# Kernel tuning notes

Measured on AMD Instinct MI355X. Metric: run time of the kernel, lower is better.

Reference implementation:

```python
import math
import numpy as np
import jax
import jax.numpy as jnp
from jax import lax

D_MODEL = 2048
BATCH = 4
SEQ = 2048
DEPTH = 2
DEC_BATCH = 1
DEC_SEQ = 16384

LRU_WIDTH = D_MODEL // 2
LRU_BLOCKS = 16
LRU_BLOCK_W = LRU_WIDTH // LRU_BLOCKS
LRU_CONV_W = 4
LRU_C = 8.0
S5_WIDTH = D_MODEL // 2
S5_GROUP_CH = 16
S5_GROUPS = S5_WIDTH // S5_GROUP_CH
S5_STATE = 64
HEAD_DIM = 64
ATT_GROUPS = ((128, 1), (512, 4), (2048, 16))
N_ATT_GROUPS = 3
ATT_WIDTH = 3 * D_MODEL // 4
ATT_HEADS = ATT_WIDTH // HEAD_DIM
HEADS_PER_GROUP = ATT_HEADS // N_ATT_GROUPS
ATT_OUT = HEADS_PER_GROUP * HEAD_DIM
Q_BLOCK = 128
REL_BUCKETS = 32
REL_MAX_DIST = 1024
D_FF = 11 * D_MODEL // 4
N_NORMS = 6
N_IN = 2 * LRU_WIDTH + S5_WIDTH + 3 * ATT_WIDTH + 3 * D_MODEL
RMS_EPS = 1e-6
NEG_INF = -1e30


def _t5_buckets(rel):
    half = REL_BUCKETS // 2
    max_exact = half // 2
    sign = (rel > 0).astype(np.int32) * half
    n = np.abs(rel)
    large = max_exact + (np.log(np.maximum(n, 1) / max_exact)
                         / np.log(REL_MAX_DIST / max_exact) * (half - max_exact)).astype(np.int32)
    large = np.minimum(large, half - 1)
    return sign + np.where(n < max_exact, n, large)


def _rmsnorm(x, g):
    x32 = x.astype(jnp.float32)
    y = x32 * lax.rsqrt(jnp.mean(x32 * x32, axis=-1, keepdims=True) + RMS_EPS)
    return (y * g.astype(jnp.float32)).astype(x.dtype)


def _swiglu(h, w1, w3, w2):
    return (jax.nn.silu(h @ w1) * (h @ w3)) @ w2


def _centred_dwconv(x, w, b):
    T = x.shape[1]
    left = LRU_CONV_W // 2
    xp = jnp.pad(x, ((0, 0), (left, LRU_CONV_W - 1 - left), (0, 0)))
    y = b
    for kk in range(LRU_CONV_W):
        y = y + xp[:, kk:kk + T] * w[kk]
    return y


def _linear_combine(e1, e2):
    a1, b1 = e1
    a2, b2 = e2
    return a1 * a2, a2 * b1 + b2


def _complex_combine(e1, e2):
    ar1, ai1, br1, bi1 = e1
    ar2, ai2, br2, bi2 = e2
    return (ar2 * ar1 - ai2 * ai1, ar2 * ai1 + ai2 * ar1,
            ar2 * br1 - ai2 * bi1 + br2, ar2 * bi1 + ai2 * br1 + bi2)


def _rglru_direction(xc, wa, ba, wx, bx, lam, reverse):
    B, T, W = xc.shape
    xb = xc.reshape(B, T, LRU_BLOCKS, LRU_BLOCK_W)
    r = jax.nn.sigmoid(jnp.einsum('btni,nij->btnj', xb, wa).reshape(B, T, W) + ba)
    i = jax.nn.sigmoid(jnp.einsum('btni,nij->btnj', xb, wx).reshape(B, T, W) + bx)
    log_a = -LRU_C * r * jax.nn.softplus(-lam.astype(jnp.float32))
    a = jnp.exp(log_a)
    b = jnp.sqrt(-jnp.expm1(2.0 * log_a)) * (i * xc)
    _, h = lax.associative_scan(_linear_combine, (a, b), axis=1, reverse=reverse)
    return h


def _s5_direction(u, lam_re, lam_im, log_dt, b_re, b_im, c_re, c_im, reverse):
    B, T, _ = u.shape
    lr = lam_re.astype(jnp.float32)
    li = lam_im.astype(jnp.float32)
    dt = jnp.exp(log_dt.astype(jnp.float32))[:, None]
    mag = jnp.exp(lr * dt)
    ar = mag * jnp.cos(li * dt)
    ai = mag * jnp.sin(li * dt)
    den = lr * lr + li * li
    cr = ((ar - 1.0) * lr + ai * li) / den
    ci = (ai * lr - (ar - 1.0) * li) / den
    bbr = cr[..., None] * b_re - ci[..., None] * b_im
    bbi = cr[..., None] * b_im + ci[..., None] * b_re
    ug = u.reshape(B, T, S5_GROUPS, S5_GROUP_CH)
    bur = jnp.einsum('btgc,gpc->btgp', ug, bbr)
    bui = jnp.einsum('btgc,gpc->btgp', ug, bbi)
    arb = jnp.broadcast_to(ar, bur.shape)
    aib = jnp.broadcast_to(ai, bur.shape)
    _, _, xr, xi = lax.associative_scan(_complex_combine, (arb, aib, bur, bui), axis=1, reverse=reverse)
    y = jnp.einsum('btgp,gcp->btgc', xr, c_re) - jnp.einsum('btgp,gcp->btgc', xi, c_im)
    return y.reshape(B, T, S5_WIDTH)


def _dilated_attention(q, k, v, rel_bias):
    B, T, H, Dh = q.shape
    n_blk = T // Q_BLOCK
    q = q * (HEAD_DIM ** -0.5)
    specs = []
    for g, (window, dil) in enumerate(ATT_GROUPS):
        n_side = (window // 2) // dil
        offs = dil * np.arange(-n_side, n_side + 1)
        hs = slice(g * HEADS_PER_GROUP, (g + 1) * HEADS_PER_GROUP)
        bias = rel_bias[_t5_buckets(offs)][:, hs].T.astype(jnp.float32)
        specs.append((offs, bias, q[:, :, hs], k[:, :, hs], v[:, :, hs]))

    def block(i):
        pos = i * Q_BLOCK + jnp.arange(Q_BLOCK)
        outs, lses = [], []
        for offs, bias, qg, kg, vg in specs:
            idx = pos[:, None] + offs[None, :]
            valid = (idx >= 0) & (idx < T)
            idx = jnp.clip(idx, 0, T - 1)
            qb = lax.dynamic_slice_in_dim(qg, i * Q_BLOCK, Q_BLOCK, axis=1)
            kb = jnp.take(kg, idx, axis=1)
            vb = jnp.take(vg, idx, axis=1)
            s = jnp.einsum('bqhd,bqjhd->bhqj', qb, kb).astype(jnp.float32) + bias[None, :, None, :]
            s = jnp.where(valid[None, None], s, NEG_INF)
            lse = jax.nn.logsumexp(s, axis=-1)
            p = jnp.exp(s - lse[..., None])
            outs.append(jnp.einsum('bhqj,bqjhd->bqhd', p, vb.astype(jnp.float32)))
            lses.append(lse)
        wts = jnp.transpose(jax.nn.softmax(jnp.stack(lses, axis=-1), axis=-1), (0, 2, 1, 3))
        o = jnp.sum(jnp.stack(outs, axis=-1) * wts[..., None, :], axis=-1)
        return o.reshape(B, Q_BLOCK, ATT_OUT).astype(q.dtype)

    y = lax.map(block, jnp.arange(n_blk))
    return jnp.transpose(y, (1, 0, 2, 3)).reshape(B, T, ATT_OUT)


def _mixer(h, w_in, conv_w, conv_b, lru_wa, lru_ba, lru_wx, lru_bx, lru_L,
           lam_re, lam_im, log_dt, b_re, b_im, c_re, c_im, s5_d, glu_w, glu_b,
           w_br_lru, w_br_s5, w_br_att, w_out, rel_bias):
    B, T, _ = h.shape
    z = h @ w_in
    cuts = np.cumsum([LRU_WIDTH, LRU_WIDTH, S5_WIDTH, ATT_WIDTH, ATT_WIDTH, ATT_WIDTH, D_MODEL, D_MODEL])
    xl, gl, u, q, k, v, ga, gb, gc = jnp.split(z, [int(c) for c in cuts], axis=-1)
    xc = _centred_dwconv(xl, conv_w, conv_b).astype(jnp.float32)
    y_lru = (_rglru_direction(xc, lru_wa[0], lru_ba[0], lru_wx[0], lru_bx[0], lru_L[0], False)
             + _rglru_direction(xc, lru_wa[1], lru_ba[1], lru_wx[1], lru_bx[1], lru_L[1], True))
    y_lru = y_lru.astype(h.dtype) * jax.nn.gelu(gl)
    u32 = u.astype(jnp.float32)
    y = (_s5_direction(u32, lam_re[0], lam_im[0], log_dt[0], b_re[0], b_im[0], c_re[0], c_im[0], False)
         + _s5_direction(u32, lam_re[1], lam_im[1], log_dt[1], b_re[1], b_im[1], c_re[1], c_im[1], True)
         + s5_d * u32)
    y1 = jax.nn.gelu(y)
    y_s5 = (y1 * jax.nn.sigmoid(y1 @ glu_w + glu_b)).astype(h.dtype)
    y_att = _dilated_attention(q.reshape(B, T, ATT_HEADS, HEAD_DIM), k.reshape(B, T, ATT_HEADS, HEAD_DIM),
                               v.reshape(B, T, ATT_HEADS, HEAD_DIM), rel_bias)
    m = (jax.nn.sigmoid(ga) * (y_lru @ w_br_lru)
         + jax.nn.sigmoid(gb) * (y_s5 @ w_br_s5)
         + jax.nn.sigmoid(gc) * (y_att @ w_br_att))
    return m @ w_out


def _trunk(x, params):
    (norm_g, w_in, lru_conv_w, lru_conv_b, lru_wa, lru_ba, lru_wx, lru_bx, lru_L,
     s5_lam_re, s5_lam_im, s5_log_dt, s5_b_re, s5_b_im, s5_c_re, s5_c_im, s5_d, s5_glu_w, s5_glu_b,
     rel_bias, w_br_lru, w_br_s5, w_br_att, w_out, ffn_w1, ffn_w3, ffn_w2) = params
    for l in range(DEPTH):
        g = norm_g[l]
        h = _rmsnorm(x, g[0])
        x = x + 0.5 * _rmsnorm(_swiglu(h, ffn_w1[l, 0], ffn_w3[l, 0], ffn_w2[l, 0]), g[1])
        h = _rmsnorm(x, g[2])
        mix = _mixer(h, w_in[l], lru_conv_w[l], lru_conv_b[l], lru_wa[l], lru_ba[l], lru_wx[l], lru_bx[l], lru_L[l],
                     s5_lam_re[l], s5_lam_im[l], s5_log_dt[l], s5_b_re[l], s5_b_im[l], s5_c_re[l], s5_c_im[l],
                     s5_d[l], s5_glu_w[l], s5_glu_b[l], w_br_lru[l], w_br_s5[l], w_br_att[l], w_out[l], rel_bias)
        x = x + _rmsnorm(mix, g[3])
        h = _rmsnorm(x, g[4])
        x = x + 0.5 * _rmsnorm(_swiglu(h, ffn_w1[l, 1], ffn_w3[l, 1], ffn_w2[l, 1]), g[5])
    return x


def setup_inputs(seed: int = 0) -> dict:
    key = jax.random.key(seed)
    ks = jax.random.split(key, 32)
    f32 = jnp.float32
    L, D = DEPTH, D_MODEL

    def nrm(k, shape, scale):
        return jax.random.normal(k, shape, f32) * scale

    x_prompt = nrm(ks[0], (BATCH, SEQ, D), 1.0)
    x_sample = nrm(ks[1], (DEC_BATCH, DEC_SEQ, D), 1.0)
    norm_g = 1.0 + nrm(ks[2], (L, N_NORMS, D), 0.02)
    w_in = nrm(ks[3], (L, D, N_IN), D ** -0.5)
    lru_conv_w = nrm(ks[4], (L, LRU_CONV_W, LRU_WIDTH), LRU_CONV_W ** -0.5)
    lru_conv_b = nrm(ks[5], (L, LRU_WIDTH), 0.01)
    lru_wa = nrm(ks[6], (L, 2, LRU_BLOCKS, LRU_BLOCK_W, LRU_BLOCK_W), LRU_BLOCK_W ** -0.5)
    lru_ba = nrm(ks[7], (L, 2, LRU_WIDTH), 0.01)
    lru_wx = nrm(ks[8], (L, 2, LRU_BLOCKS, LRU_BLOCK_W, LRU_BLOCK_W), LRU_BLOCK_W ** -0.5)
    lru_bx = nrm(ks[9], (L, 2, LRU_WIDTH), 0.01)
    a_init = jax.random.uniform(ks[10], (L, 2, LRU_WIDTH), f32, 0.9, 0.999) ** (1.0 / LRU_C)
    lru_L = jnp.log(a_init) - jnp.log1p(-a_init)
    n_idx = jnp.arange(S5_STATE, dtype=f32)
    s5_lam_re = -0.5 + nrm(ks[11], (L, 2, S5_GROUPS, S5_STATE), 0.02)
    s5_lam_im = jnp.pi * n_idx + nrm(ks[12], (L, 2, S5_GROUPS, S5_STATE), 0.02)
    s5_log_dt = jax.random.uniform(ks[13], (L, 2, S5_GROUPS), f32, math.log(1e-3), math.log(1e-1))
    s5_b_re = nrm(ks[14], (L, 2, S5_GROUPS, S5_STATE, S5_GROUP_CH), (2 * S5_GROUP_CH) ** -0.5)
    s5_b_im = nrm(ks[15], (L, 2, S5_GROUPS, S5_STATE, S5_GROUP_CH), (2 * S5_GROUP_CH) ** -0.5)
    s5_c_re = nrm(ks[16], (L, 2, S5_GROUPS, S5_GROUP_CH, S5_STATE), 0.5)
    s5_c_im = nrm(ks[17], (L, 2, S5_GROUPS, S5_GROUP_CH, S5_STATE), 0.5)
    s5_d = nrm(ks[18], (L, S5_WIDTH), 1.0)
    s5_glu_w = nrm(ks[19], (L, S5_WIDTH, S5_WIDTH), S5_WIDTH ** -0.5)
    s5_glu_b = nrm(ks[20], (L, S5_WIDTH), 0.01)
    rel_bias = nrm(ks[21], (REL_BUCKETS, ATT_HEADS), 0.5)
# ... rest of the reference not shown
```

## Files before the change

### kernel.hip

```cpp
#include <hip/hip_runtime.h>
#include <hip/hip_cooperative_groups.h>
#include <cstdio>
namespace cg = cooperative_groups;

#ifndef PROBE2
#define PROBE2 0
#endif
#define PREP(bit) for (int _r = 0; _r < (((PROBE2 >> (bit)) & 1) ? 2 : 1); ++_r)
#ifndef ONE_LAUNCH
#define ONE_LAUNCH 1
#endif

#define LAS __attribute__((address_space(3)))
typedef unsigned short bf16_t;
typedef short bf16x8 __attribute__((ext_vector_type(8)));
typedef float f32x4 __attribute__((ext_vector_type(4)));
typedef unsigned u32x4 __attribute__((ext_vector_type(4)));
typedef unsigned u32x2 __attribute__((ext_vector_type(2)));

constexpr int DM = 2048, MT = 24576, DFF = 5632, NSUB = MT / 16, NCHK = MT / 64;
constexpr float RMS_EPS = 1e-6f;
constexpr int LDS_BYTES = 147456;
constexpr int LDX = 2048 + 64;

constexpr size_t MiB = (size_t)1 << 20;
constexpr size_t SM_G = 0, SM_Y = 8 * MiB, SM_APOW = 24 * MiB, SM_BBAR = 26 * MiB, SM_KD = 27 * MiB, SM_LWT = 29 * MiB,
                 SM_SA = 30 * MiB, SM_SH = 33 * MiB, SM_CIN = 36 * MiB, SM_LSE = 39 * MiB, SM_RS = 41 * MiB + 512 * 1024, SM_BAR = 41 * MiB + 768 * 1024;
constexpr size_t WS_W = 42 * MiB, WS_H = 122 * MiB, WS_BIG = 222 * MiB, WS_END = 918 * MiB;
constexpr size_t B_XL = WS_BIG, B_GL = WS_BIG + 48 * MiB, B_A2 = WS_BIG + 96 * MiB, B_Q = WS_BIG + 192 * MiB, B_K = WS_BIG + 264 * MiB,
                 B_V = WS_BIG + 336 * MiB, B_GA = WS_BIG + 408 * MiB, B_GB = WS_BIG + 504 * MiB, B_GC = WS_BIG + 600 * MiB;
constexpr size_t B_HID = WS_BIG, B_Y = B_GA, B_Y1 = B_K, B_YATT = B_K + 48 * MiB, B_M = B_A2;
constexpr size_t O_S = 0, O_YS5 = 96 * MiB;
constexpr size_t W_13 = 0, W_2 = (size_t)11264 * LDX;
constexpr size_t W_IN = 0, W_GLU = (size_t)13824 * LDX, W_BRL = W_GLU + 1048576, W_BRS = W_BRL + 2097152, W_BRA = W_BRS + 2097152, W_OUT = W_BRA + 1048576;

struct Params { const float* in[29]; float* out; unsigned char* ws; int ph_lo, ph_hi; };

__device__ const unsigned char BUCKET[3][132] = {
 {11,11,11,11,11,11,11,11,11,11,11,11,11,11,11,10,10,10,10,10,10,10,10,10,10,10,10,10,10,10,10,10,10,10,10,10,10,10,9,9,9,9,9,9,9,9,9,9,9,9,8,8,8,8,8,8,8,7,6,5,4,3,2,1,0,17,18,19,20,21,22,23,24,24,24,24,24,24,24,25,25,25,25,25,25,25,25,25,25,25,25,26,26,26,26,26,26,26,26,26,26,26,26,26,26,26,26,26,26,26,26,26,26,26,27,27,27,27,27,27,27,27,27,27,27,27,27,27,27,0,0,0},
 {13,13,13,13,13,13,13,13,13,13,13,13,13,13,13,13,13,13,13,13,13,13,13,12,12,12,12,12,12,12,12,12,12,12,12,12,12,12,12,12,12,12,11,11,11,11,11,11,11,11,11,11,10,10,10,10,10,10,9,9,9,8,8,4,0,20,24,24,25,25,25,26,26,26,26,26,26,27,27,27,27,27,27,27,27,27,27,28,28,28,28,28,28,28,28,28,28,28,28,28,28,28,28,28,28,28,29,29,29,29,29,29,29,29,29,29,29,29,29,29,29,29,29,29,29,29,29,29,29,0,0,0},
 {15,15,15,15,15,15,15,15,15,15,15,15,15,15,15,15,15,15,15,15,15,15,15,15,15,15,15,15,15,15,14,14,14,14,14,14,14,14,14,14,14,14,14,14,14,13,13,13,13,13,13,13,13,13,12,12,12,12,12,11,11,10,10,9,0,25,26,26,27,27,28,28,28,28,28,29,29,29,29,29,29,29,29,29,30,30,30,30,30,30,30,30,30,30,30,30,30,30,30,31,31,31,31,31,31,31,31,31,31,31,31,31,31,31,31,31,31,31,31,31,31,31,31,31,31,31,31,31,31,0,0,0}};

__device__ __forceinline__ unsigned cvt_pk_bf16(float lo, float hi) { unsigned r; asm("v_cvt_pk_bf16_f32 %0, %1, %2" : "=v"(r) : "v"(lo), "v"(hi)); return r; }
__device__ __forceinline__ bf16_t f2bf(float f) { return (bf16_t)(cvt_pk_bf16(f, 0.f) & 0xffffu); }
__device__ __forceinline__ float bf2f(bf16_t b) { return __uint_as_float(((unsigned)b) << 16); }
__device__ __forceinline__ float bflo(unsigned w) { return __uint_as_float(w << 16); }
__device__ __forceinline__ float bfhi(unsigned w) { return __uint_as_float(w & 0xffff0000u); }
__device__ __forceinline__ float sigm(float x) { return __builtin_amdgcn_rcpf(1.0f + __expf(-x)); }
__device__ __forceinline__ float silu(float x) { return x * sigm(x); }
__device__ __forceinline__ float gelu_t(float x) { return x * sigm(1.5957691216057308f * (x + 0.044715f * x * x * x)); }
__device__ __forceinline__ float wave_sum(float v) {
#pragma unroll
    for (int o = 32; o >= 1; o >>= 1) v += __shfl_xor(v, o);
    return v;
}

__device__ __forceinline__ int ltid() { int t = threadIdx.x; asm volatile("" : "+v"(t)); return t; }
__device__ __forceinline__ int lbid() { int b = blockIdx.x; asm volatile("" : "+s"(b)); return b; }

typedef float f32x2 __attribute__((ext_vector_type(2)));
__device__ __forceinline__ f32x2 exp2_2(f32x2 v) { f32x2 r; r.x = __builtin_amdgcn_exp2f(v.x); r.y = __builtin_amdgcn_exp2f(v.y); return r; }
__device__ __forceinline__ f32x2 rcp_2(f32x2 v) { f32x2 r; r.x = __builtin_amdgcn_rcpf(v.x); r.y = __builtin_amdgcn_rcpf(v.y); return r; }
__device__ __forceinline__ f32x2 swiglu2(f32x2 a, f32x2 b, float rn, float r2) { const f32x2 q = rcp_2(exp2_2(a * rn) + 1.0f); return (a * b) * (q * r2); }
__device__ __forceinline__ f32x2 gelu2(f32x2 v) { const f32x2 z = v * ((v * v) * (-0.10294324f) + (-2.3022082f)); return v * rcp_2(exp2_2(z) + 1.0f); }
__device__ __forceinline__ f32x2 sigm2(f32x2 a, float rn) { return rcp_2(exp2_2(a * rn) + 1.0f); }

constexpr int BM = 256, BK = 64, HALF = 128, HTB = HALF * BK * 2, NXCD = 8, WGM = 8;
__device__ __forceinline__ int lds_byte(int r, int c) { const int st = (r >> 4) * 2 + (c >> 5), rr = r & 15, cc = c & 31, ob = rr * 64 + cc * 2; return st * 1024 + (ob ^ (((ob >> 9) & 1) << 5)); }
__device__ __forceinline__ void stage_rc(int b, int& R, int& C) { const int st = b / 1024, sb = b % 1024, swz = sb ^ (((sb >> 9) & 1) << 5); R = (st >> 1) * 16 + swz / 64; C = (st & 1) * 32 + (swz % 64) / 2; }
__device__ __forceinline__ int perm32(int rho) { const int n = rho >> 4, i = rho & 15; return 8 * (i >> 2) + 4 * n + (i & 3); }

struct Unit { int pm, pn, b; };
struct Gemm { const bf16_t* A; const bf16_t* Bt; int lda, ldb, K, nM, nN, nb; size_t sA, sB; };
struct Order {
    int nM, nN, nwg, tot, G, c, nb;
    __device__ void init(const Gemm& g, int G_, int c_) { nM = g.nM; nN = g.nN; nwg = nM * nN; nb = g.nb; tot = nwg * nb; G = G_; c = c_; }
    __device__ bool next(int i, Unit& u) const {
        const long L = (long)i * G + c; if (L >= tot) return false;
        if (nb > 1) { const int b = (int)(L / nwg), rem = (int)(L % nwg); u.b = b; u.pm = rem % nM; u.pn = rem / nM; return true; }
        int wgid = (int)L; { const int q = nwg / NXCD, r = nwg % NXCD, xcd = wgid % NXCD, off = wgid / NXCD; wgid = (xcd < r ? xcd * (q + 1) : r * (q + 1) + (xcd - r) * q) + off; }
        const int nig = WGM * nN, gid = wgid / nig, fm = gid * WGM, gsz = (nM - fm) < WGM ? (nM - fm) : WGM;
        u.pm = fm + ((wgid % nig) % gsz); u.pn = (wgid % nig) / gsz; u.b = 0; return true;
    }
};

template <class Epi>
__device__ __forceinline__ void gemm_phase(LAS unsigned char* lds, const Gemm g, const Epi& E) {
    Order S; S.init(g, (int)gridDim.x, lbid());
    const int tid = ltid(), wid = __builtin_amdgcn_readfirstlane(tid >> 6), lane = tid & 63, wr = wid >> 2, wc = wid & 3, fr = lane & 15, fq = lane >> 4;
    const int K = g.K, nt = K / BK;
    unsigned voffA[2], voffB[2];
#pragma unroll
    for (int i = 0; i < 2; ++i) { int R, C; stage_rc(tid * 16 + i * 8192, R, C); const int Rb = Epi::PERM ? ((R & ~31) + perm32(R & 31)) : R;
        voffA[i] = (unsigned)(R * g.lda + C) * 2u; voffB[i] = (unsigned)(Rb * g.ldb + C) * 2u; }
    const size_t kstep = (size_t)(BK * 2);
    const size_t hstepA = (size_t)HALF * g.lda * 2, hstepB = (size_t)HALF * g.ldb * 2;
    const size_t tstepA = 2 * hstepA, tstepB = 2 * hstepB;
    const unsigned ldsw = (unsigned)wid * 1024u;
    const int aoff = lds_byte(wr * 64 + fr, fq * 8), boff = lds_byte(wc * 32 + fr, fq * 8);
#define PG8_SA(b, h) (((b) * 2 + (h)) * HTB)
#define PG8_SB(b, h) ((4 + (b) * 2 + (h)) * HTB)
#define PG8_STAGE(bufoff, gbase, voff) do { _Pragma("unroll") for (int _i = 0; _i < 2; ++_i) \
        __builtin_amdgcn_global_load_lds((const unsigned*)((const char*)(gbase) + (voff)[_i]), (LAS unsigned*)(lds + (bufoff) + ldsw + _i * 8192), 16, 0, 0); } while (0)
#define PG8_LDA(dst, b, h) do { _Pragma("unroll") for (int m = 0; m < 4; ++m) _Pragma("unroll") for (int k = 0; k < 2; ++k) dst[m][k] = *(const LAS bf16x8*)(lds + PG8_SA(b, h) + aoff + m * 2048 + k * 1024); } while (0)
#define PG8_LDB(dst, b, h) do { _Pragma("unroll") for (int n = 0; n < 2; ++n) _Pragma("unroll") for (int k = 0; k < 2; ++k) dst[n][k] = *(const LAS bf16x8*)(lds + PG8_SB(b, h) + boff + n * 2048 + k * 1024); } while (0)
#define PG8_MMA(ai, bj, At, Bt) do { __builtin_amdgcn_s_setprio(1); _Pragma("unroll") for (int m = 0; m < 4; ++m) _Pragma("unroll") for (int n = 0; n < 2; ++n) _Pragma("unroll") for (int k = 0; k < 2; ++k) \
        acc[ai][bj][m][n] = __builtin_amdgcn_mfma_f32_16x16x32_bf16(Bt[n][k], At[m][k], acc[ai][bj][m][n], 0, 0, 0); __builtin_amdgcn_s_setprio(0); } while (0)
#define PG8_WAIT_V(n) asm volatile("s_waitcnt vmcnt(" #n ")" ::: "memory")
#define PG8_WAIT_L(n) asm volatile("s_waitcnt lgkmcnt(" #n ")" ::: "memory")
#define PG8_BAR __builtin_amdgcn_s_barrier()
#define PG8_SCHED __builtin_amdgcn_sched_barrier(0)
    Unit cur, nxt; int ui = 0;
    if (!S.next(0, cur)) return;
    f32x4 acc[2][2][4][2];
#pragma unroll
    for (int a = 0; a < 2; ++a)
#pragma unroll
        for (int b = 0; b < 2; ++b)
#pragma unroll
            for (int m = 0; m < 4; ++m)
#pragma unroll
                for (int n = 0; n < 2; ++n) acc[a][b][m][n] = (f32x4){0.f, 0.f, 0.f, 0.f};
    bf16x8 At[4][2], B0[2][2], B1[2][2];
    const char* cA = (const char*)(g.A + (size_t)cur.b * g.sA) + (size_t)cur.pm * tstepA; const char* cB = (const char*)(g.Bt + (size_t)cur.b * g.sB) + (size_t)cur.pn * tstepB;
    float pre[8];
    E.prefetch(pre, cur, wr, fr);
    PG8_STAGE(PG8_SB(0, 0), cB, voffB); PG8_STAGE(PG8_SA(0, 0), cA, voffA); PG8_STAGE(PG8_SB(0, 1), cB + hstepB, voffB); PG8_STAGE(PG8_SA(0, 1), cA + hstepA, voffA);
    if (wr == 1) PG8_BAR;
    PG8_WAIT_V(4); PG8_BAR;
    PG8_STAGE(PG8_SB(1, 0), cB + kstep, voffB); PG8_STAGE(PG8_SA(1, 0), cA + kstep, voffA); PG8_STAGE(PG8_SB(1, 1), cB + hstepB + kstep, voffB);
    PG8_WAIT_V(6); PG8_BAR;
    for (;;) {
        const bool has_next = S.next(ui + 1, nxt);
        const char* nA = has_next ? (const char*)(g.A + (size_t)nxt.b * g.sA) + (size_t)nxt.pm * tstepA : cA; const char* nB = has_next ? (const char*)(g.Bt + (size_t)nxt.b * g.sB) + (size_t)nxt.pn * tstepB : cB;
        for (int t = 0; t < nt; t += 2) {
            const bool last = (t == nt - 2);
            const char* a1 = cA + (size_t)(t + 1) * kstep;
            const char* a2 = last ? nA : cA + (size_t)(t + 2) * kstep; const char* b2 = last ? nB : cB + (size_t)(t + 2) * kstep;
            const char* a3 = a2 + kstep; const char* b3 = b2 + kstep;
            PG8_LDB(B0, 0, 0); PG8_SCHED; PG8_LDA(At, 0, 0); PG8_STAGE(PG8_SA(1, 1), a1 + hstepA, voffA);
            PG8_WAIT_L(8); PG8_BAR; PG8_WAIT_L(0); PG8_MMA(0, 0, At, B0); PG8_BAR; PG8_SCHED;
            PG8_LDB(B1, 0, 1); PG8_STAGE(PG8_SB(0, 0), b2, voffB);
            PG8_BAR; PG8_WAIT_L(0); PG8_MMA(0, 1, At, B1); PG8_BAR;
            PG8_LDA(At, 0, 1); PG8_STAGE(PG8_SA(0, 0), a2, voffA);
            PG8_BAR; PG8_WAIT_L(0); PG8_MMA(1, 0, At, B0); PG8_BAR; PG8_SCHED;
            PG8_STAGE(PG8_SB(0, 1), b2 + hstepB, voffB);
            PG8_WAIT_V(6); PG8_BAR; PG8_MMA(1, 1, At, B1); PG8_BAR;
            PG8_LDB(B0, 1, 0); PG8_SCHED; PG8_LDA(At, 1, 0); PG8_STAGE(PG8_SA(0, 1), a2 + hstepA, voffA);
            PG8_WAIT_L(8); PG8_BAR; PG8_WAIT_L(0); PG8_MMA(0, 0, At, B0); PG8_BAR; PG8_SCHED;
            PG8_LDB(B1, 1, 1); PG8_STAGE(PG8_SB(1, 0), b3, voffB);
            PG8_BAR; PG8_WAIT_L(0); PG8_MMA(0, 1, At, B1); PG8_BAR;
            PG8_LDA(At, 1, 1); PG8_STAGE(PG8_SA(1, 0), a3, voffA);
            PG8_BAR; PG8_WAIT_L(0); PG8_MMA(1, 0, At, B0); PG8_BAR; PG8_SCHED;
            PG8_STAGE(PG8_SB(1, 1), b3 + hstepB, voffB);
            PG8_WAIT_V(6); PG8_BAR; PG8_MMA(1, 1, At, B1); PG8_BAR;
        }
        E(acc, cur, wr, wc, fr, fq, pre);
        if (!has_next) break;
#pragma unroll
        for (int a = 0; a < 2; ++a)
#pragma unroll
            for (int b = 0; b < 2; ++b)
#pragma unroll
                for (int m = 0; m < 4; ++m)
#pragma unroll
                    for (int n = 0; n < 2; ++n) acc[a][b][m][n] = (f32x4){0.f, 0.f, 0.f, 0.f};
        cur = nxt; cA = nA; cB = nB; ++ui;
        E.prefetch(pre, cur, wr, fr);
    }
    PG8_WAIT_V(0);
    if (wr == 0) PG8_BAR;
    PG8_BAR;
#undef PG8_SA
#undef PG8_SB
#undef PG8_STAGE
#undef PG8_LDA
#undef PG8_LDB
#undef PG8_MMA
#undef PG8_WAIT_V
#undef PG8_WAIT_L
#undef PG8_BAR
#undef PG8_SCHED
}

#define GAS __attribute__((address_space(1)))
__device__ __forceinline__ u32x4 gld16(const void* p) { return *(const GAS u32x4*)(unsigned long long)p; }
__device__ __forceinline__ void gst16(void* p, u32x4 v) { *(GAS u32x4*)(unsigned long long)p = v; }
__device__ __forceinline__ void gst16nt(void* p, u32x4 v) { __builtin_nontemporal_store(v, (GAS u32x4*)(unsigned long long)p); }
typedef const f32x4 (&AccRef)[2][2][4][2];
__device__ __forceinline__ u32x4 pack8(f32x4 v0, f32x4 v1) { u32x4 w; w.x = cvt_pk_bf16(v0[0], v0[1]); w.y = cvt_pk_bf16(v0[2], v0[3]); w.z = cvt_pk_bf16(v1[0], v1[1]); w.w = cvt_pk_bf16(v1[2], v1[3]); return w; }
__device__ __forceinline__ void unpack8(u32x4 w, f32x4& v0, f32x4& v1) { v0 = (f32x4){bflo(w.x), bfhi(w.x), bflo(w.y), bfhi(w.y)}; v1 = (f32x4){bflo(w.z), bfhi(w.z), bflo(w.w), bfhi(w.w)}; }

struct EpiSwiglu {
    static constexpr bool PERM = true; bf16_t* O; const float* rs;
    __device__ __forceinline__ void prefetch(float (&pre)[8], const Unit& u, int wr, int fr) const {
#pragma unroll
        for (int i = 0; i < 8; ++i) pre[i] = rs[u.pm * BM + wr * 64 + fr + (i >> 2) * HALF + (i & 3) * 16]; }
    __device__ __forceinline__ void operator()(AccRef acc, const Unit& u, int wr, int wc, int fr, int fq, const float (&pre)[8]) const {
        const int row0 = u.pm * BM + wr * 64 + fr, col = u.pn * 128 + wc * 32 + 8 * fq;
#pragma unroll
        for (int ai = 0; ai < 2; ++ai)
#pragma unroll
            for (int m = 0; m < 4; ++m) {
                f32x4 v0, v1; const float r = pre[ai * 4 + m], rn = r * -1.4426950408889634f, r2 = r * r;
                { const f32x4 a0 = acc[ai][0][m][0], a1 = acc[ai][0][m][1], b0 = acc[ai][1][m][0], b1 = acc[ai][1][m][1];
                  const f32x2 o0 = swiglu2((f32x2){a0[0], a0[1]}, (f32x2){b0[0], b0[1]}, rn, r2), o1 = swiglu2((f32x2){a0[2], a0[3]}, (f32x2){b0[2], b0[3]}, rn, r2);
                  const f32x2 o2 = swiglu2((f32x2){a1[0], a1[1]}, (f32x2){b1[0], b1[1]}, rn, r2), o3 = swiglu2((f32x2){a1[2], a1[3]}, (f32x2){b1[2], b1[3]}, rn, r2);
                  v0 = (f32x4){o0.x, o0.y, o1.x, o1.y}; v1 = (f32x4){o2.x, o2.y, o3.x, o3.y}; }
                gst16nt(O + (size_t)(row0 + ai * HALF + m * 16) * DFF + col, pack8(v0, v1));
            }
    }
};
struct EpiBf16 {
    static constexpr bool PERM = true; bf16_t* O; int ldc;
    __device__ __forceinline__ void prefetch(float (&pre)[8], const Unit&, int, int) const {
#pragma unroll
        for (int i = 0; i < 8; ++i) pre[i] = 0.f; }
    __device__ __forceinline__ void operator()(AccRef acc, const Unit& u, int wr, int wc, int fr, int fq, const float (&pre)[8]) const {
        const int row0 = u.pm * BM + wr * 64 + fr, col0 = u.pn * BM + wc * 32 + 8 * fq;
#pragma unroll
        for (int ai = 0; ai < 2; ++ai)
#pragma unroll
            for (int m = 0; m < 4; ++m)
#pragma unroll
                for (int bj = 0; bj < 2; ++bj)
                    gst16(O + (size_t)(row0 + ai * HALF + m * 16) * ldc + col0 + bj * HALF, pack8(acc[ai][bj][m][0], acc[ai][bj][m][1]));
    }
};
struct EpiWin {
    static constexpr bool PERM = true; unsigned char* ws; const float* rs;
    __device__ __forceinline__ void prefetch(float (&pre)[8], const Unit& u, int wr, int fr) const {
#pragma unroll
        for (int i = 0; i < 8; ++i) pre[i] = rs[u.pm * BM + wr * 64 + fr + (i >> 2) * HALF + (i & 3) * 16]; }
    __device__ __forceinline__ void operator()(AccRef acc, const Unit& u, int wr, int wc, int fr, int fq, const float (&pre)[8]) const {
        const int pn = u.pn; int act, ld, cb; size_t base;
        if (pn < 4) { act = 0; ld = 1024; cb = pn * 256; base = B_XL; }
        else if (pn < 8) { act = 1; ld = 1024; cb = (pn - 4) * 256; base = B_GL; }
        else if (pn < 12) { act = 2; ld = 0; cb = (pn - 8) * 256; base = B_A2; }
        else if (pn < 18) { act = 3; ld = 1536; cb = (pn - 12) * 256; base = B_Q; }
        else if (pn < 24) { act = 0; ld = 1536; cb = (pn - 18) * 256; base = B_K; }
        else if (pn < 30) { act = 0; ld = 1536; cb = (pn - 24) * 256; base = B_V; }
        else if (pn < 38) { act = 4; ld = 2048; cb = (pn - 30) * 256; base = B_GA; }
        else if (pn < 46) { act = 4; ld = 2048; cb = (pn - 38) * 256; base = B_GB; }
        else { act = 4; ld = 2048; cb = (pn - 46) * 256; base = B_GC; }
        bf16_t* O = (bf16_t*)(ws + base);
        const int row0 = u.pm * BM + wr * 64 + fr, col0 = cb + wc * 32 + 8 * fq;
#pragma unroll
        for (int ai = 0; ai < 2; ++ai)
#pragma unroll
            for (int m = 0; m < 4; ++m)
#pragma unroll
                for (int bj = 0; bj < 2; ++bj) {
                    const int row = row0 + ai * HALF + m * 16, col = col0 + bj * HALF;
                    const float r = pre[ai * 4 + m]; f32x4 v0 = acc[ai][bj][m][0], v1 = acc[ai][bj][m][1];
                    if (act == 1) { v0 *= r; v1 *= r;
                        const f32x2 o0 = gelu2((f32x2){v0[0], v0[1]}), o1 = gelu2((f32x2){v0[2], v0[3]}), o2 = gelu2((f32x2){v1[0], v1[1]}), o3 = gelu2((f32x2){v1[2], v1[3]});
                        v0 = (f32x4){o0.x, o0.y, o1.x, o1.y}; v1 = (f32x4){o2.x, o2.y, o3.x, o3.y}; }
                    else if (act == 4) { const float rn = r * -1.4426950408889634f;
                        const f32x2 o0 = sigm2((f32x2){v0[0], v0[1]}, rn), o1 = sigm2((f32x2){v0[2], v0[3]}, rn), o2 = sigm2((f32x2){v1[0], v1[1]}, rn), o3 = sigm2((f32x2){v1[2], v1[3]}, rn);
                        v0 = (f32x4){o0.x, o0.y, o1.x, o1.y}; v1 = (f32x4){o2.x, o2.y, o3.x, o3.y}; }
                    else { const float rr = act == 3 ? r * 0.125f : r; v0 *= rr; v1 *= rr; }
                    size_t off;
                    if (act == 2) off = ((size_t)(col >> 4) * NSUB + (row >> 4)) * 512 + (row & 15) * 16 + (col & 15);
                    else off = (size_t)row * ld + col;
                    gst16nt(O + off, pack8(v0, v1));
                }
    }
};
struct EpiS {
    static constexpr bool PERM = false; float* S;
    __device__ __forceinline__ void prefetch(float (&pre)[8], const Unit&, int, int) const {
#pragma unroll
        for (int i = 0; i < 8; ++i) pre[i] = 0.f; }
    __device__ __forceinline__ void operator()(AccRef acc, const Unit& u, int wr, int wc, int fr, int fq, const float (&pre)[8]) const {
        const int row0 = u.pm * BM + wr * 64 + fr, col0 = wc * 32 + 4 * fq;
        float* base = S + (size_t)u.b * NSUB * 256;
#pragma unroll
        for (int ai = 0; ai < 2; ++ai)
#pragma unroll
            for (int m = 0; m < 4; ++m)
#pragma unroll
                for (int bj = 0; bj < 2; ++bj)
#pragma unroll
                    for (int n = 0; n < 2; ++n)
                        *(f32x4*)(base + (size_t)(row0 + ai * HALF + m * 16) * 256 + col0 + bj * HALF + n * 16) = acc[ai][bj][m][n];
    }
};
struct EpiY {
    static constexpr bool PERM = true; bf16_t* Y1;
    __device__ __forceinline__ void prefetch(float (&pre)[8], const Unit&, int, int) const {
#pragma unroll
        for (int i = 0; i < 8; ++i) pre[i] = 0.f; }
    __device__ __forceinline__ void operator()(AccRef acc, const Unit& u, int wr, int wc, int fr, int fq, const float (&pre)[8]) const {
        const int row0 = u.pm * BM + wr * 64 + fr, n0 = wc * 32 + 8 * fq;
#pragma unroll
        for (int ai = 0; ai < 2; ++ai)
#pragma unroll
            for (int m = 0; m < 4; ++m)
#pragma unroll
                for (int bj = 0; bj < 2; ++bj) {
                    const int j = row0 + ai * HALF + m * 16, nn = n0 + bj * HALF, tok = j * 16 + (nn >> 4);
                    f32x4 v0 = acc[ai][bj][m][0], v1 = acc[ai][bj][m][1];
#pragma unroll
                    for (int q = 0; q < 4; ++q) { v0[q] = gelu_t(v0[q]); v1[q] = gelu_t(v1[q]); }
                    gst16(Y1 + (size_t)tok * 1024 + u.b * 16 + (nn & 15), pack8(v0, v1));
                }
    }
};
struct EpiGlu {
    static constexpr bool PERM = true; const bf16_t* Y1; bf16_t* O; const float* bias;
    __device__ __forceinline__ void prefetch(float (&pre)[8], const Unit&, int, int) const {
#pragma unroll
        for (int i = 0; i < 8; ++i) pre[i] = 0.f; }
    __device__ __forceinline__ void operator()(AccRef acc, const Unit& u, int wr, int wc, int fr, int fq, const float (&pre)[8]) const {
        const int row0 = u.pm * BM + wr * 64 + fr, col0 = u.pn * BM + wc * 32 + 8 * fq;
        f32x4 bv[2][2];
#pragma unroll
        for (int bj = 0; bj < 2; ++bj) { bv[bj][0] = *(const GAS f32x4*)(unsigned long long)(bias + col0 + bj * HALF); bv[bj][1] = *(const GAS f32x4*)(unsigned long long)(bias + col0 + bj * HALF + 4); }
#pragma unroll
        for (int ai = 0; ai < 2; ++ai) {
// ... 383 lines not shown
        for (int i = 0; i < 5; ++i) { const int e = tid + 512 * i, kk = e >> 3, c8 = e & 7;
            if (e < 2176) {
                if (kk < 256) *(u32x4*)(Ks + kk * 72 + c8 * 8) = kreg[i];
#pragma unroll
                for (int j = 0; j < 8; ++j) Vt[(c8 * 8 + j) * 320 + (kk ^ (c8 << 3))] = (bf16_t)((vreg[i][j >> 1] >> ((j & 1) * 16)) & 0xffffu); } }
        const bf16x8 aq0 = q0r, aq1 = q1r;
        __syncthreads();
        if (it + G_ < total) ATT_LOAD(it + G_);
        asm volatile("" ::: "memory");
        const float* bs = BT + G.hd * 132;
        f32x4 s[9];
#pragma unroll
        for (int kt = 0; kt < 9; ++kt) { const bf16_t* kr = Ks + (16 * w + 16 * kt + fr) * 72 + fq * 8;
            f32x4 a = (f32x4){0.f, 0.f, 0.f, 0.f};
            a = __builtin_amdgcn_mfma_f32_16x16x32_bf16(aq0, *(const bf16x8*)kr, a, 0, 0, 0);
            a = __builtin_amdgcn_mfma_f32_16x16x32_bf16(aq1, *(const bf16x8*)(kr + 32), a, 0, 0, 0); s[kt] = a; }
        float mx[4], ls[4];
#pragma unroll
        for (int i = 0; i < 4; ++i) { const int qi = fq * 4 + i; float m = -3.0e38f;
#pragma unroll
            for (int kt = 0; kt < 9; ++kt) { const int rel = 16 * kt + fr - 64 - qi, klat = G.q0 - 64 + 16 * w + 16 * kt + fr;
                const bool ok = rel >= -64 && rel <= 64 && klat >= 0 && klat < G.n_lat; const int bi = min(max(rel + 64, 0), 128);
                const float v = ok ? s[kt][i] + bs[bi] : -1.0e30f; s[kt][i] = v; m = fmaxf(m, v); }
            m = fmaxf(m, __shfl_xor(m, 1)); m = fmaxf(m, __shfl_xor(m, 2)); m = fmaxf(m, __shfl_xor(m, 4)); m = fmaxf(m, __shfl_xor(m, 8));
            float sum = 0.f;
#pragma unroll
            for (int kt = 0; kt < 9; ++kt) { const float pv = __expf(s[kt][i] - m); s[kt][i] = pv; sum += pv; }
            sum += __shfl_xor(sum, 1); sum += __shfl_xor(sum, 2); sum += __shfl_xor(sum, 4); sum += __shfl_xor(sum, 8);
            mx[i] = m; ls[i] = sum; }
        bf16_t* Pw = Ps + w * 16 * 168;
#pragma unroll
        for (int i = 0; i < 4; ++i) {
#pragma unroll
            for (int kt = 0; kt < 9; ++kt) Pw[(fq * 4 + i) * 168 + 16 * kt + fr] = f2bf(s[kt][i]);
            Pw[(fq * 4 + i) * 168 + 144 + fr] = 0; }
        __syncthreads();
        f32x4 o[4];
#pragma unroll
        for (int nt = 0; nt < 4; ++nt) o[nt] = (f32x4){0.f, 0.f, 0.f, 0.f};
#pragma unroll
        for (int ks = 0; ks < 5; ++ks) { const bf16x8 ap = *(const bf16x8*)(Pw + fr * 168 + ks * 32 + fq * 8);
#pragma unroll
            for (int nt = 0; nt < 4; ++nt) { const int dim = nt * 16 + fr; o[nt] = __builtin_amdgcn_mfma_f32_16x16x32_bf16(ap, *(const bf16x8*)(Vt + dim * 320 + ((16 * w + ks * 32 + fq * 8) ^ ((dim >> 3) << 3))), o[nt], 0, 0, 0); } }
        __syncthreads();
#pragma unroll
        for (int i = 0; i < 4; ++i) { const float inv = 1.0f / ls[i];
#pragma unroll
            for (int nt = 0; nt < 4; ++nt) Pw[(fq * 4 + i) * 168 + nt * 16 + fr] = f2bf(o[nt][i] * inv);
            if (fr == 0) LSE[(size_t)(G.seq_start + G.r + G.dil * (G.q0 + 16 * w + fq * 4 + i)) * 24 + G.hd] = mx[i] + __logf(ls[i]); }
        __syncthreads();
#pragma unroll
        for (int h = 0; h < 2; ++h) { const int c = lane + 64 * h, row = c >> 3, c8 = c & 7;
            *(u32x4*)(Qb + (size_t)(G.seq_start + G.r + G.dil * (G.q0 + 16 * w + row)) * 1536 + G.hd * 64 + c8 * 8) = *(const u32x4*)(Pw + row * 168 + c8 * 8); }
        __syncthreads();
    }
#undef ATT_LOAD
}
__device__ void attn_combine(const Params& p) {
    const bf16_t* Ab = (const bf16_t*)(p.ws + B_Q); const float* LSE = (const float*)(p.ws + SM_LSE); bf16_t* YA = (bf16_t*)(p.ws + B_YATT);
    for (int e = lbid() * 512 + ltid(); e < MT * 64; e += gridDim.x * 512) {
        const int tok = e >> 6, h = (e >> 3) & 7, c8 = e & 7;
        const float l0 = LSE[(size_t)tok * 24 + h], l1 = LSE[(size_t)tok * 24 + 8 + h], l2 = LSE[(size_t)tok * 24 + 16 + h];
        const float m = fmaxf(l0, fmaxf(l1, l2)); float w0 = __expf(l0 - m), w1 = __expf(l1 - m), w2 = __expf(l2 - m); const float inv = 1.0f / (w0 + w1 + w2); w0 *= inv; w1 *= inv; w2 *= inv;
        f32x4 a0, a1, b0, b1, c0, c1;
        const u32x4 ua = *(const u32x4*)(Ab + (size_t)tok * 1536 + h * 64 + c8 * 8), ub = *(const u32x4*)(Ab + (size_t)tok * 1536 + (8 + h) * 64 + c8 * 8), uc = *(const u32x4*)(Ab + (size_t)tok * 1536 + (16 + h) * 64 + c8 * 8);
        asm volatile("" ::: "memory");
        unpack8(ua, a0, a1); unpack8(ub, b0, b1); unpack8(uc, c0, c1);
        *(u32x4*)(YA + (size_t)tok * 512 + h * 64 + c8 * 8) = pack8(a0 * w0 + b0 * w1 + c0 * w2, a1 * w0 + b1 * w1 + c1 * w2);
    }
}


#define XB_TMO      128
#define XB_XCNT(j)  (256  + 64 * (j))
#define XB_XSUB(j)  (1280 + 64 * (j))
#define XB_XGEN(j)  (2304 + 64 * (j))
#define XB_TOP      3328
#define XB_TOPGEN   3392
#define XCD_BAR_WORDS 3456
#define XB_SPIN_CAP (1u << 18)
__device__ __forceinline__ unsigned xb_ld(unsigned* p)              { return __hip_atomic_load(p, __ATOMIC_RELAXED, __HIP_MEMORY_SCOPE_AGENT); }
__device__ __forceinline__ unsigned xb_add(unsigned* p, unsigned v) { return __hip_atomic_fetch_add(p, v, __ATOMIC_RELAXED, __HIP_MEMORY_SCOPE_AGENT); }
__device__ __forceinline__ unsigned xb_xcc_id() { return (unsigned)__builtin_amdgcn_s_getreg((3 << 11) | 20) & 0xFu; }
#define XB_SPIN(cond, bar) do { unsigned _sp = 0; while (cond) { __builtin_amdgcn_s_sleep(1); \
    if ((++_sp & 255u) == 0u) { if (xb_ld(&(bar)[XB_TMO])) break; if (_sp > XB_SPIN_CAP) { atomicAdd(&(bar)[XB_TMO], 1u); break; } } } } while (0)
struct XcdBarrier { unsigned* bar; unsigned x; volatile LAS unsigned* st; };
__device__ __forceinline__ XcdBarrier xcd_barrier_post(unsigned* bar, volatile LAS unsigned* st) {
    XcdBarrier b; b.bar = bar; b.x = xb_xcc_id(); b.st = st;
    if (threadIdx.x == 0) (void)xb_add(&bar[XB_XCNT(b.x)], 1u);
    return b;
}
__device__ __forceinline__ void xcd_barrier_complete(unsigned* bar, unsigned x, unsigned& nloc, unsigned& nx) {
    const unsigned G = gridDim.x * gridDim.y * gridDim.z;
    unsigned sum, cnt, mine, sp = 0u;
    for (;;) {
        sum = 0u; cnt = 0u; mine = 0u;
#pragma unroll
        for (unsigned j = 0; j < 16; ++j) { const unsigned c = xb_ld(&bar[XB_XCNT(j)]); sum += c; cnt += (c > 0u) ? 1u : 0u; mine = (j == x) ? c : mine; }
        if (sum == G) break;
        __builtin_amdgcn_s_sleep(1);
        if ((++sp & 255u) == 0u) { if (xb_ld(&bar[XB_TMO])) break; if (sp > XB_SPIN_CAP) { atomicAdd(&bar[XB_TMO], 1u); break; } }
    }
    nloc = mine > 0u ? mine : 1u; nx = cnt > 0u ? cnt : 1u;
}
__device__ __forceinline__ void xcd_barrier(const XcdBarrier& b) {
    asm volatile("s_waitcnt vmcnt(0)" ::: "memory");
    __syncthreads();
    if (threadIdx.x == 0) {
        unsigned* bar = b.bar;
        __builtin_amdgcn_s_waitcnt(0);
        unsigned nloc = b.st[0], nx = b.st[1];
        if (nloc == 0u) { xcd_barrier_complete(bar, b.x, nloc, nx); b.st[0] = nloc; b.st[1] = nx; }
        const unsigned old = xb_add(&bar[XB_XSUB(b.x)], 1u);
        const unsigned gen = old / nloc;
        if (old + 1u == (gen + 1u) * nloc) {
            __builtin_amdgcn_fence(__ATOMIC_RELEASE, "agent");
            asm volatile("s_waitcnt vmcnt(0)" ::: "memory");
            const unsigned og = xb_add(&bar[XB_TOP], 1u);
            const unsigned tg = og / nx;
            if (og + 1u == (tg + 1u) * nx) xb_add(&bar[XB_TOPGEN], 1u);
            else XB_SPIN(xb_ld(&bar[XB_TOPGEN]) == tg, bar);
            __builtin_amdgcn_fence(__ATOMIC_ACQUIRE, "agent");
            xb_add(&bar[XB_XGEN(b.x)], 1u);
            asm volatile("s_waitcnt vmcnt(0)" ::: "memory");
        } else {
            XB_SPIN(xb_ld(&bar[XB_XGEN(b.x)]) == gen, bar);
            __builtin_amdgcn_fence(__ATOMIC_ACQUIRE, "agent");
            asm volatile("s_waitcnt vmcnt(0)" ::: "memory");
        }
    }
    __syncthreads();
}

__device__ __forceinline__ Gemm mk_gemm(const bf16_t* A, int lda, const bf16_t* Bt, int ldb, int K, int nM, int nN, int nb = 1, size_t sA = 0, size_t sB = 0) {
    Gemm g; g.A = A; g.Bt = Bt; g.lda = lda; g.ldb = ldb; g.K = K; g.nM = nM; g.nN = nN; g.nb = nb; g.sA = sA; g.sB = sB; return g; }

__global__ __launch_bounds__(512, 2) void mega(Params p) {
    extern __shared__ __attribute__((aligned(16))) unsigned char shm[];
    LAS unsigned char* lds = (LAS unsigned char*)shm;
    cg::grid_group grid = cg::this_grid();
    volatile LAS unsigned* xst = (volatile LAS unsigned*)(lds + LDS_BYTES - 16);
    XcdBarrier xb; xb.bar = (unsigned*)(p.ws + SM_BAR); xb.x = 0; xb.st = xst;
    if (p.ph_hi - p.ph_lo > 1) { if (threadIdx.x == 0) { xst[0] = 0u; xst[1] = 0u; } __syncthreads(); xb = xcd_barrier_post((unsigned*)(p.ws + SM_BAR), xst); }
#pragma nounroll
    for (int ph = p.ph_lo; ph < p.ph_hi; ++ph) {
        unsigned char* ws = p.ws; asm volatile("" : "+s"(ws));
        const int l = ph == 0 ? 0 : (ph - 1) / 14, kind = ph == 0 ? 0 : (ph - 1) % 14 + 1;
        bf16_t* W = (bf16_t*)(ws + WS_W); bf16_t* H = (bf16_t*)(ws + WS_H);
        bf16_t* HID = (bf16_t*)(ws + B_HID); bf16_t* Y = (bf16_t*)(ws + B_Y); bf16_t* A2 = (bf16_t*)(ws + B_A2);
        bf16_t* Y1 = (bf16_t*)(ws + B_Y1); bf16_t* Mb = (bf16_t*)(ws + B_M);
        unsigned char* ob = (unsigned char*)p.out; asm volatile("" : "+s"(ob));
        bf16_t* YS5 = (bf16_t*)(ob + O_YS5); const float* RSp = (const float*)(ws + SM_RS);
        const float* ng = p.in[2]; const float* gl_ = ng + l * 6 * DM;
#ifdef PROBE_MASK
        for (int rep = 0, reps = ((PROBE_MASK >> kind) & 1) ? 2 : 1; rep < reps; ++rep)
#endif
        switch (kind) {
        case 0:
            PREP(0) cvt_ffn(p, shm, 0, 0); s5_stage1(p, 0);
            PREP(1) norm_rows(p, 0, 0.f, nullptr);
            break;
        case 1: case 12: {
            EpiSwiglu e; e.O = HID; e.rs = RSp; gemm_phase(lds, mk_gemm(H, LDX, W + W_13, LDX, DM, MT / 256, 44), e);
        } break;
        case 2: case 13: {
            EpiBf16 e; e.O = Y; e.ldc = DM; gemm_phase(lds, mk_gemm(HID, DFF, W + W_2, DFF, DFF, MT / 256, 8), e);
        } break;
        case 3:
            PREP(0) cvt_mixer(p, shm, l);
            s5_stage2(p, l);
            norm_rows(p, 1, 0.5f, gl_ + 1 * DM);
            if ((PROBE2 >> 1) & 1) norm_rows(p, 1, 0.0f, gl_ + 1 * DM);
            break;
        case 4: {
            EpiWin e; e.ws = ws; e.rs = RSp; gemm_phase(lds, mk_gemm(H, LDX, W + W_IN, LDX, DM, MT / 256, 54), e);
        } break;
        case 5: {
            PREP(3) { EpiS e; e.S = (float*)(ob + O_S); gemm_phase(lds, mk_gemm(A2, 512, (const bf16_t*)(ws + SM_G), 256, 256, NSUB / 256, 1, 64, (size_t)NSUB * 512, 65536), e); }
            __syncthreads();
            PREP(4) lru_items<0>(p, shm, l);
            attn_items(p, shm);
        } break;
        case 6:
            PREP(5) { lru_carry(p); s5_bscan(p, shm); attn_combine(p); }
            s5_stage3(p, l);
            break;
        case 7: {
            PREP(3) { EpiY e; e.Y1 = Y1; gemm_phase(lds, mk_gemm(A2, 512, (const bf16_t*)(ws + SM_Y), 512, 512, NSUB / 256, 1, 64, (size_t)NSUB * 512, 131072), e); }
            __syncthreads();
            lru_items<1>(p, shm, l);
        } break;
        case 8: {
            EpiGlu e; e.Y1 = Y1; e.O = YS5; e.bias = p.in[20] + l * 1024; gemm_phase(lds, mk_gemm(Y1, 1024, W + W_GLU, 1024, 1024, MT / 256, 4), e);
        } break;
        case 9: {
            { EpiMerge<true> e; e.Gt = (const bf16_t*)(ws + B_GA); e.Mo = Mb; gemm_phase(lds, mk_gemm((const bf16_t*)(ws + B_GL), 1024, W + W_BRL, 1024, 1024, MT / 256, 8), e); }
            { EpiMerge<false> e; e.Gt = (const bf16_t*)(ws + B_GB); e.Mo = Mb; gemm_phase(lds, mk_gemm(YS5, 1024, W + W_BRS, 1024, 1024, MT / 256, 8), e); }
            { EpiMerge<false> e; e.Gt = (const bf16_t*)(ws + B_GC); e.Mo = Mb; gemm_phase(lds, mk_gemm((const bf16_t*)(ws + B_YATT), 512, W + W_BRA, 512, 512, MT / 256, 8), e); }
        } break;
        case 10: {
            EpiBf16 e; e.O = Y; e.ldc = DM; gemm_phase(lds, mk_gemm(Mb, DM, W + W_OUT, DM, DM, MT / 256, 8), e);
        } break;
        case 11:
            PREP(0) cvt_ffn(p, shm, l, 1);
            norm_rows(p, 1, 1.0f, gl_ + 3 * DM);
            if ((PROBE2 >> 1) & 1) norm_rows(p, 1, 0.0f, gl_ + 3 * DM);
            break;
        default:
            if (l == 0) { PREP(0) cvt_ffn(p, shm, 1, 0); s5_stage1(p, 1); }
            norm_rows(p, l == 0 ? 1 : 2, 0.5f, gl_ + 5 * DM);
            break;
        }
        if (ph + 1 < p.ph_hi) { if (p.ph_hi > 4096) grid.sync(); else xcd_barrier(xb); }
    }
}
constexpr int N_PHASES = 1 + 2 * 14;

extern "C" void kernel_launch(void* const* d_in, const int* in_sizes, int n_in, void* d_out, int out_size, void* d_ws, size_t ws_size, hipStream_t stream) {
    static int grid = 0;
    if (grid == 0) {
        if (n_in != 29 || ws_size < WS_END) { fprintf(stderr, "kernel_launch: need 29 inputs and %zu bytes of workspace (got %d, %zu)\n", (size_t)WS_END, n_in, ws_size); grid = -1; return; }
        if (hipFuncSetAttribute((const void*)mega, hipFuncAttributeMaxDynamicSharedMemorySize, LDS_BYTES) != hipSuccess) { fprintf(stderr, "hipFuncSetAttribute failed\n"); grid = -1; return; }
        int dev = 0, cus = 0, per_cu = 0;
        (void)hipGetDevice(&dev); (void)hipDeviceGetAttribute(&cus, hipDeviceAttributeMultiprocessorCount, dev);
        (void)hipOccupancyMaxActiveBlocksPerMultiprocessor(&per_cu, (const void*)mega, 512, LDS_BYTES);
        if (per_cu < 1) per_cu = 1;
        (void)hipGetLastError();
        grid = cus * 1;
    }
    if (grid < 0) return;
    Params p{};
    for (int i = 0; i < 29; ++i) p.in[i] = (const float*)d_in[i];
    p.out = (float*)d_out; p.ws = (unsigned char*)d_ws;
#if ONE_LAUNCH
    p.ph_lo = 0; p.ph_hi = N_PHASES;
    if (hipMemsetAsync((char*)d_ws + SM_BAR, 0, XCD_BAR_WORDS * sizeof(unsigned), stream) != hipSuccess) { fprintf(stderr, "memset of the barrier words failed\n"); return; }
    void* args[] = {&p};
    hipError_t e = hipLaunchCooperativeKernel((void*)mega, dim3(grid), dim3(512), args, LDS_BYTES, stream);
    if (e != hipSuccess) fprintf(stderr, "cooperative launch failed: %s (grid %d)\n", hipGetErrorString(e), grid);
#else
    for (int ph = 0; ph < N_PHASES; ++ph) { p.ph_lo = ph; p.ph_hi = ph + 1; hipLaunchKernelGGL(mega, dim3(grid), dim3(512), LDS_BYTES, stream, p); }
#endif
}
```

Baseline: 11.36 ms.

## Use per-XCD atomic ticket queues with work stealing for dense GEMM tile scheduling

Replaces the static round-robin tile assignment in the large dense GEMM phases (FFN up/down, input projection, output projection) with dynamic scheduling. Each workgroup draws tickets from a per-XCD atomic counter, with the counter chosen from the hardware XCC id, and steals from other XCDs' ranges once its own range is exhausted. The next tile is claimed mid-loop and handed through LDS so the prefetch pipeline stays intact. This targets tail imbalance and stragglers across CUs, at the cost of atomics, an extra memset and more LDS slot traffic.

```diff
diff --git a/kernel.hip b/kernel.hip
--- a/kernel.hip
+++ b/kernel.hip
@@ -84,8 +84,9 @@
     }
 };
 
-template <class Epi>
-__device__ __forceinline__ void gemm_phase(LAS unsigned char* lds, const Gemm g, const Epi& E) {
+__device__ __forceinline__ unsigned hw_xcc_id() { return (unsigned)__builtin_amdgcn_s_getreg((3 << 11) | 20) & 0xFu; }
+template <class Epi, bool DYN = false>
+__device__ __forceinline__ void gemm_phase(LAS unsigned char* lds, const Gemm g, const Epi& E, unsigned* ctr = nullptr) {
     Order S; S.init(g, (int)gridDim.x, lbid());
     const int tid = ltid(), wid = __builtin_amdgcn_readfirstlane(tid >> 6), lane = tid & 63, wr = wid >> 2, wc = wid & 3, fr = lane & 15, fq = lane >> 4;
     const int K = g.K, nt = K / BK;
@@ -111,7 +112,18 @@
 #define PG8_BAR __builtin_amdgcn_s_barrier()
 #define PG8_SCHED __builtin_amdgcn_sched_barrier(0)
     Unit cur, nxt; int ui = 0;
-    if (!S.next(0, cur)) return;
+    LAS int* slot = (LAS int*)(lds + 131072 + 64);
+    const int xcd = (int)(hw_xcc_id() & 7u); int ticket = 0;
+    auto rng_cnt = [&](int x) { const int q = S.nwg / NXCD, r = S.nwg % NXCD; return q + (x < r ? 1 : 0); };
+    auto rng_start = [&](int x) { const int q = S.nwg / NXCD, r = S.nwg % NXCD; return x < r ? x * (q + 1) : r * (q + 1) + (x - r) * q; };
+    auto decode = [&](int wgid, Unit& u) { const int nig = WGM * S.nN, gid = wgid / nig, fm = gid * WGM, gsz = (S.nM - fm) < WGM ? (S.nM - fm) : WGM; u.pm = fm + ((wgid % nig) % gsz); u.pn = (wgid % nig) / gsz; u.b = 0; };
+    auto issue = [&]() { if (tid == 0) ticket = (int)__hip_atomic_fetch_add(ctr + xcd * 16, 1u, __ATOMIC_RELAXED, __HIP_MEMORY_SCOPE_AGENT); };
+    auto publish = [&](int si) { if (tid == 0) { int wg = -1;
+            if (ticket < rng_cnt(xcd)) wg = rng_start(xcd) + ticket;
+            else { for (int k = 1; k < 8; ++k) { const int x2 = (xcd + k) & 7; const int t2 = (int)__hip_atomic_fetch_add(ctr + x2 * 16, 1u, __ATOMIC_RELAXED, __HIP_MEMORY_SCOPE_AGENT); if (t2 < rng_cnt(x2)) { wg = rng_start(x2) + t2; break; } } }
+            slot[si] = wg; } };
+    if (DYN) { issue(); publish(0); __syncthreads(); const int w0 = __builtin_amdgcn_readfirstlane(slot[0]); if (w0 < 0) return; decode(w0, cur); issue(); }
+    else if (!S.next(0, cur)) return;
     f32x4 acc[2][2][4][2];
 #pragma unroll
     for (int a = 0; a < 2; ++a)
@@ -131,10 +143,12 @@
     PG8_STAGE(PG8_SB(1, 0), cB + kstep, voffB); PG8_STAGE(PG8_SA(1, 0), cA + kstep, voffA); PG8_STAGE(PG8_SB(1, 1), cB + hstepB + kstep, voffB);
     PG8_WAIT_V(6); PG8_BAR;
     for (;;) {
-        const bool has_next = S.next(ui + 1, nxt);
+        bool has_next = DYN ? false : S.next(ui + 1, nxt);
         const char* nA = has_next ? (const char*)(g.A + (size_t)nxt.b * g.sA) + (size_t)nxt.pm * tstepA : cA; const char* nB = has_next ? (const char*)(g.Bt + (size_t)nxt.b * g.sB) + (size_t)nxt.pn * tstepB : cB;
         for (int t = 0; t < nt; t += 2) {
             const bool last = (t == nt - 2);
+            if (DYN && last) { const int nw = __builtin_amdgcn_readfirstlane(slot[(ui + 1) & 1]); has_next = nw >= 0;
+                if (has_next) { decode(nw, nxt); nA = (const char*)g.A + (size_t)nxt.pm * tstepA; nB = (const char*)g.Bt + (size_t)nxt.pn * tstepB; } }
             const char* a1 = cA + (size_t)(t + 1) * kstep;
             const char* a2 = last ? nA : cA + (size_t)(t + 2) * kstep; const char* b2 = last ? nB : cB + (size_t)(t + 2) * kstep;
             const char* a3 = a2 + kstep; const char* b3 = b2 + kstep;
@@ -152,6 +166,7 @@
             PG8_BAR; PG8_WAIT_L(0); PG8_MMA(0, 1, At, B1); PG8_BAR;
             PG8_LDA(At, 1, 1); PG8_STAGE(PG8_SA(1, 0), a3, voffA);
             PG8_BAR; PG8_WAIT_L(0); PG8_MMA(1, 0, At, B0); PG8_BAR; PG8_SCHED;
+            if (DYN && t == 0) publish((ui + 1) & 1);
             PG8_STAGE(PG8_SB(1, 1), b3 + hstepB, voffB);
             PG8_WAIT_V(6); PG8_BAR; PG8_MMA(1, 1, At, B1); PG8_BAR;
         }
@@ -166,6 +181,7 @@
 #pragma unroll
                     for (int n = 0; n < 2; ++n) acc[a][b][m][n] = (f32x4){0.f, 0.f, 0.f, 0.f};
         cur = nxt; cA = nA; cB = nB; ++ui;
+        if (DYN) issue();
         E.prefetch(pre, cur, wr, fr);
     }
     PG8_WAIT_V(0);
@@ -855,6 +871,7 @@
         unsigned char* ob = (unsigned char*)p.out; asm volatile("" : "+s"(ob));
         bf16_t* YS5 = (bf16_t*)(ob + O_YS5); const float* RSp = (const float*)(ws + SM_RS);
         const float* ng = p.in[2]; const float* gl_ = ng + l * 6 * DM;
+        unsigned* dynq = (unsigned*)(ws + SM_BAR) + XCD_BAR_WORDS;
 #ifdef PROBE_MASK
         for (int rep = 0, reps = ((PROBE_MASK >> kind) & 1) ? 2 : 1; rep < reps; ++rep)
 #endif
@@ -864,10 +881,10 @@
             PREP(1) norm_rows(p, 0, 0.f, nullptr);
             break;
         case 1: case 12: {
-            EpiSwiglu e; e.O = HID; e.rs = RSp; gemm_phase(lds, mk_gemm(H, LDX, W + W_13, LDX, DM, MT / 256, 44), e);
+            EpiSwiglu e; e.O = HID; e.rs = RSp; gemm_phase<EpiSwiglu, true>(lds, mk_gemm(H, LDX, W + W_13, LDX, DM, MT / 256, 44), e, dynq + (l * 6 + (kind == 1 ? 0 : 4)) * 128);
         } break;
         case 2: case 13: {
-            EpiBf16 e; e.O = Y; e.ldc = DM; gemm_phase(lds, mk_gemm(HID, DFF, W + W_2, DFF, DFF, MT / 256, 8), e);
+            EpiBf16 e; e.O = Y; e.ldc = DM; gemm_phase<EpiBf16, true>(lds, mk_gemm(HID, DFF, W + W_2, DFF, DFF, MT / 256, 8), e, dynq + (l * 6 + (kind == 2 ? 1 : 5)) * 128);
         } break;
         case 3:
             PREP(0) cvt_mixer(p, shm, l);
@@ -876,7 +893,7 @@
             if ((PROBE2 >> 1) & 1) norm_rows(p, 1, 0.0f, gl_ + 1 * DM);
             break;
         case 4: {
-            EpiWin e; e.ws = ws; e.rs = RSp; gemm_phase(lds, mk_gemm(H, LDX, W + W_IN, LDX, DM, MT / 256, 54), e);
+            EpiWin e; e.ws = ws; e.rs = RSp; gemm_phase<EpiWin, true>(lds, mk_gemm(H, LDX, W + W_IN, LDX, DM, MT / 256, 54), e, dynq + (l * 6 + 2) * 128);
         } break;
         case 5: {
             PREP(3) { EpiS e; e.S = (float*)(ob + O_S); gemm_phase(lds, mk_gemm(A2, 512, (const bf16_t*)(ws + SM_G), 256, 256, NSUB / 256, 1, 64, (size_t)NSUB * 512, 65536), e); }
@@ -902,7 +919,7 @@
             { EpiMerge<false> e; e.Gt = (const bf16_t*)(ws + B_GC); e.Mo = Mb; gemm_phase(lds, mk_gemm((const bf16_t*)(ws + B_YATT), 512, W + W_BRA, 512, 512, MT / 256, 8), e); }
         } break;
         case 10: {
-            EpiBf16 e; e.O = Y; e.ldc = DM; gemm_phase(lds, mk_gemm(Mb, DM, W + W_OUT, DM, DM, MT / 256, 8), e);
+            EpiBf16 e; e.O = Y; e.ldc = DM; gemm_phase<EpiBf16, true>(lds, mk_gemm(Mb, DM, W + W_OUT, DM, DM, MT / 256, 8), e, dynq + (l * 6 + 3) * 128);
         } break;
         case 11:
             PREP(0) cvt_ffn(p, shm, l, 1);
@@ -935,9 +952,9 @@
     Params p{};
     for (int i = 0; i < 29; ++i) p.in[i] = (const float*)d_in[i];
     p.out = (float*)d_out; p.ws = (unsigned char*)d_ws;
+    if (hipMemsetAsync((char*)d_ws + SM_BAR, 0, (XCD_BAR_WORDS + 12 * 128) * sizeof(unsigned), stream) != hipSuccess) { fprintf(stderr, "memset of the barrier / ticket words failed\n"); return; }
 #if ONE_LAUNCH
     p.ph_lo = 0; p.ph_hi = N_PHASES;
-    if (hipMemsetAsync((char*)d_ws + SM_BAR, 0, XCD_BAR_WORDS * sizeof(unsigned), stream) != hipSuccess) { fprintf(stderr, "memset of the barrier words failed\n"); return; }
     void* args[] = {&p};
     hipError_t e = hipLaunchCooperativeKernel((void*)mega, dim3(grid), dim3(512), args, LDS_BYTES, stream);
     if (e != hipSuccess) fprintf(stderr, "cooperative launch failed: %s (grid %d)\n", hipGetErrorString(e), grid);
```

New measurement: 11.31 ms. About the same (-0.4%).
